# Kernel optimization log

Hardware: AMD Instinct MI355X
Metric: run time of the kernel (lower is better)

The kernel has to match this reference:

```python
import math
import jax, jax.numpy as jnp
from jax import lax
import numpy as np

D_MODEL = 1024
BATCH = 32
SEQ = 256
DEPTH = 1
DEC_BATCH = 8
DEC_SEQ = 1024
PAST_LEN = 256

GRID_W = 64
A_WIDTH = D_MODEL // 2
B_WIDTH = D_MODEL - A_WIDTH
H_A = 4
DV_A = A_WIDTH // H_A
DK_A = DV_A // 2
H_B = 4
DV_B = B_WIDTH // H_B
DK_B = DV_B // 2
GATE_RANK = 16
GATE_NORM = 16.0
GLA_CHUNK = 64
D_FF = 4 * D_MODEL
N_MOD = 6
Q_BLOCK = 128
ROPE_BASE = 10000.0
EPS = 1e-6


def rmsnorm(x, g):
    xf = x.astype(jnp.float32)
    y = xf * lax.rsqrt(jnp.mean(xf * xf, axis=-1, keepdims=True) + EPS)
    return (y * g.astype(jnp.float32)).astype(x.dtype)


def rope_1d(x, pos):
    half = x.shape[-1] // 2
    inv = ROPE_BASE ** (-jnp.arange(half, dtype=jnp.float32) / half)
    ang = pos.astype(jnp.float32)[:, None] * inv[None, :]
    cos, sin = jnp.cos(ang).astype(x.dtype), jnp.sin(ang).astype(x.dtype)
    x1, x2 = x[..., :half], x[..., half:]
    return jnp.concatenate([x1 * cos - x2 * sin, x1 * sin + x2 * cos], axis=-1)


def rope2d(x, row_pos, col_pos):
    d = x.shape[-1] // 2
    return jnp.concatenate([rope_1d(x[..., :d], row_pos), rope_1d(x[..., d:], col_pos)], axis=-1)


def diff_attention(q1, q2, k1, k2, v, lam):
    B, H, Lq, d = q1.shape
    nb = Lq // Q_BLOCK
    scale = d ** -0.5

    def to_blocks(q):
        return jnp.moveaxis(q.reshape(B, H, nb, Q_BLOCK, d), 2, 0)

    def one_block(qs):
        a1, a2 = qs
        s1 = jnp.einsum('bhqd,bhkd->bhqk', a1, k1).astype(jnp.float32) * scale
        s2 = jnp.einsum('bhqd,bhkd->bhqk', a2, k2).astype(jnp.float32) * scale
        p = jax.nn.softmax(s1, axis=-1) - lam * jax.nn.softmax(s2, axis=-1)
        return jnp.einsum('bhqk,bhkv->bhqv', p.astype(v.dtype), v)

    o = lax.map(one_block, (to_blocks(q1), to_blocks(q2)))
    return jnp.moveaxis(o, 0, 2).reshape(B, H, Lq, v.shape[-1])


def gla_scan(q, k, v, g, s0):
    B, H, L, dk = q.shape
    dv = v.shape[-1]
    n = L // GLA_CHUNK

    def chunks(t):
        return jnp.moveaxis(t.astype(jnp.float32).reshape(B, H, n, GLA_CHUNK, t.shape[-1]), 2, 0)

    causal = jnp.tril(jnp.ones((GLA_CHUNK, GLA_CHUNK), dtype=bool))[:, :, None]

    def step(S, inp):
        qc, kc, vc, gc = inp
        b = jnp.cumsum(gc, axis=-2)
        o_inter = jnp.einsum('bhtk,bhkv->bhtv', qc * jnp.exp(b), S)
        diff = b[..., :, None, :] - b[..., None, :, :]
        decay = jnp.where(causal, jnp.exp(jnp.where(causal, diff, 0.0)), 0.0)
        att = jnp.einsum('bhtk,bhsk,bhtsk->bhts', qc, kc, decay)
        o = o_inter + jnp.einsum('bhts,bhsv->bhtv', att, vc)
        b_last = b[..., -1:, :]
        S_new = jnp.exp(b_last)[..., 0, :, None] * S + jnp.einsum('bhsk,bhsv->bhkv', kc * jnp.exp(b_last - b), vc)
        return S_new, o

    S_fin, o = lax.scan(step, s0.astype(jnp.float32), (chunks(q), chunks(k), chunks(v), chunks(g)))
    return jnp.moveaxis(o, 0, 2).reshape(B, H, L, dv), S_fin


def adaln(cvec, lw):
    m = jax.nn.silu(cvec) @ lw['w_ada'] + lw['b_ada']
    return [t[:, None, :] for t in jnp.split(m, N_MOD, axis=-1)]


def token_mixers(h, lw, lam_init, pos, ctx_k, ctx_v, s0_f, s0_b):
    B, L, _ = h.shape
    sizes = [H_A * 2 * DK_A, H_A * 2 * DK_A, H_A * DV_A, H_B * DK_B, H_B * DK_B,
             H_B * DV_B, H_B * DV_B, GATE_RANK, GATE_RANK]
    cuts = [int(s) for s in np.cumsum(sizes)[:-1]]
    qa, ka, va, qb, kb, vb, rb, glf, glb = jnp.split(h @ lw['w_in'], cuts, axis=-1)

    def heads(t, nh):
        return t.reshape(B, L, nh, -1).transpose(0, 2, 1, 3)

    qa, ka, va = heads(qa, H_A), heads(ka, H_A), heads(va, H_A)
    q1, q2, k1, k2 = qa[..., :DK_A], qa[..., DK_A:], ka[..., :DK_A], ka[..., DK_A:]
    if pos is not None:
        row_pos, col_pos = pos
        q1, q2, k1, k2 = (rope2d(t, row_pos, col_pos) for t in (q1, q2, k1, k2))
    own_k = jnp.concatenate([k1, k2], axis=-1)
    if ctx_k is not None:
        keys = jnp.concatenate([ctx_k, own_k], axis=2)
        values = jnp.concatenate([ctx_v, va], axis=2)
    else:
        keys, values = own_k, va
    f32 = jnp.float32
    lam = (jnp.exp(jnp.sum(lw['lam_q1'].astype(f32) * lw['lam_k1'].astype(f32)))
           - jnp.exp(jnp.sum(lw['lam_q2'].astype(f32) * lw['lam_k2'].astype(f32))) + lam_init)
    o_a = diff_attention(q1, q2, keys[..., :DK_A], keys[..., DK_A:], values, lam)
    o_a = rmsnorm(o_a, lw['diff_norm']) * (1.0 - lam_init)
    o_a = o_a.transpose(0, 2, 1, 3).reshape(B, L, H_A * DV_A)

    qb = heads(qb, H_B) * (DK_B ** -0.5)
    kb, vb = heads(kb, H_B), heads(vb, H_B)
    g_f = heads(jax.nn.log_sigmoid((glf @ lw['w_gate_fwd'] + lw['b_gate_fwd']).astype(f32)) / GATE_NORM, H_B)
    g_b = heads(jax.nn.log_sigmoid((glb @ lw['w_gate_bwd'] + lw['b_gate_bwd']).astype(f32)) / GATE_NORM, H_B)
    if s0_f is None:
        s0_f = jnp.zeros((B, H_B, DK_B, DV_B), f32)
        s0_b = jnp.zeros((B, H_B, DK_B, DV_B), f32)
    o_f, s_f = gla_scan(qb, kb, vb, g_f, s0_f)
    flip = lambda t: jnp.flip(t, axis=2)
    o_b, s_b = gla_scan(flip(qb), flip(kb), flip(vb), flip(g_b), s0_b)
    o_g = rmsnorm(o_f + flip(o_b), lw['gla_norm'])
    o_g = (o_g.transpose(0, 2, 1, 3).reshape(B, L, H_B * DV_B) * jax.nn.silu(rb.astype(f32))).astype(h.dtype)

    out = jnp.concatenate([o_a, o_g], axis=-1) @ lw['w_out']
    return out, (own_k, va, s_f, s_b)


def layer(x, cvec, lw, lam_init, pos, ctx_k, ctx_v, s0_f, s0_b):
    shift1, scale1, gate1, shift2, scale2, gate2 = adaln(cvec, lw)
    h = rmsnorm(x, lw['norm_attn_pre']) * (1.0 + scale1) + shift1
    mix, ctx_tensors = token_mixers(h, lw, lam_init, pos, ctx_k, ctx_v, s0_f, s0_b)
    x = x + gate1 * rmsnorm(mix, lw['norm_attn_post'])
    h2 = rmsnorm(x, lw['norm_mlp_pre']) * (1.0 + scale2) + shift2
    f = jnp.square(jax.nn.relu(h2 @ lw['w_mlp1'])) @ lw['w_mlp2']
    x = x + gate2 * rmsnorm(f, lw['norm_mlp_post'])
    return x, ctx_tensors


def setup_inputs(seed: int = 0) -> dict:
    key = jax.random.key(seed)
    ks = jax.random.split(key, 32)
    nrm = lambda k, shape, s=1.0: jax.random.normal(k, shape, jnp.float32) * s
    gain = lambda k: 1.0 + nrm(k, (DEPTH, D_MODEL), 0.05)
    in_cols = 2 * H_A * 2 * DK_A + H_A * DV_A + 2 * H_B * DK_B + 2 * H_B * DV_B + 2 * GATE_RANK
    return {
        "x_prompt": nrm(ks[0], (BATCH, SEQ, D_MODEL)),
        "x_sample": nrm(ks[1], (DEC_BATCH, DEC_SEQ, D_MODEL)),
        "c": nrm(ks[2], (DEC_BATCH, D_MODEL)),
        "cache_k": nrm(ks[3], (DEC_BATCH, DEPTH, H_A, PAST_LEN, 2 * DK_A)),
        "cache_v": nrm(ks[4], (DEC_BATCH, DEPTH, H_A, PAST_LEN, DV_A)),
        "state_fwd": nrm(ks[5], (DEC_BATCH, DEPTH, H_B, DK_B, DV_B), 0.5),
        "state_bwd": nrm(ks[6], (DEC_BATCH, DEPTH, H_B, DK_B, DV_B), 0.5),
        "c_ctx": nrm(ks[7], (D_MODEL,)),
        "w_ada": nrm(ks[8], (DEPTH, D_MODEL, N_MOD * D_MODEL), 0.5 * D_MODEL ** -0.5),
        "b_ada": nrm(ks[9], (DEPTH, N_MOD * D_MODEL), 0.02),
        "norm_attn_pre": gain(ks[10]),
        "norm_attn_post": gain(ks[11]),
        "norm_mlp_pre": gain(ks[12]),
        "norm_mlp_post": gain(ks[13]),
        "w_in": nrm(ks[14], (DEPTH, D_MODEL, in_cols), D_MODEL ** -0.5),
        "w_gate_fwd": nrm(ks[15], (DEPTH, GATE_RANK, H_B * DK_B), GATE_RANK ** -0.5),
        "b_gate_fwd": nrm(ks[16], (DEPTH, H_B * DK_B), 0.1),
        "w_gate_bwd": nrm(ks[17], (DEPTH, GATE_RANK, H_B * DK_B), GATE_RANK ** -0.5),
        "b_gate_bwd": nrm(ks[18], (DEPTH, H_B * DK_B), 0.1),
        "lam_q1": nrm(ks[19], (DEPTH, DK_A), 0.1),
        "lam_k1": nrm(ks[20], (DEPTH, DK_A), 0.1),
        "lam_q2": nrm(ks[21], (DEPTH, DK_A), 0.1),
        "lam_k2": nrm(ks[22], (DEPTH, DK_A), 0.1),
        "diff_norm": 1.0 + nrm(ks[23], (DEPTH, DV_A), 0.05),
        "gla_norm": 1.0 + nrm(ks[24], (DEPTH, DV_B), 0.05),
        "w_out": nrm(ks[25], (DEPTH, D_MODEL, D_MODEL), D_MODEL ** -0.5),
        "w_mlp1": nrm(ks[26], (DEPTH, D_MODEL, D_FF), D_MODEL ** -0.5),
        "w_mlp2": nrm(ks[27], (DEPTH, D_FF, D_MODEL), D_FF ** -0.5),
    }


def reference(x_prompt, x_sample, c, cache_k, cache_v, state_fwd, state_bwd, c_ctx,
              w_ada, b_ada, norm_attn_pre, norm_attn_post, norm_mlp_pre, norm_mlp_post,
              w_in, w_gate_fwd, b_gate_fwd, w_gate_bwd, b_gate_bwd,
              lam_q1, lam_k1, lam_q2, lam_k2, diff_norm, gla_norm, w_out, w_mlp1, w_mlp2):
    n_lat = x_sample.shape[1]
    ROWS = n_lat // GRID_W
    row_pos = jnp.repeat(jnp.arange(ROWS, dtype=jnp.int32), GRID_W)
    col_pos = jnp.arange(ROWS * GRID_W, dtype=jnp.int32) % GRID_W
    pos = (row_pos, col_pos)

    y_prompt, y_sample = x_prompt, x_sample
    new_k, new_v, new_sf, new_sb = [], [], [], []
    for l in range(DEPTH):
        lw = {
            'w_ada': w_ada[l], 'b_ada': b_ada[l],
            'norm_attn_pre': norm_attn_pre[l], 'norm_attn_post': norm_attn_post[l],
            'norm_mlp_pre': norm_mlp_pre[l], 'norm_mlp_post': norm_mlp_post[l],
            'w_in': w_in[l], 'w_gate_fwd': w_gate_fwd[l], 'b_gate_fwd': b_gate_fwd[l],
            'w_gate_bwd': w_gate_bwd[l], 'b_gate_bwd': b_gate_bwd[l],
            'lam_q1': lam_q1[l], 'lam_k1': lam_k1[l], 'lam_q2': lam_q2[l], 'lam_k2': lam_k2[l],
            'diff_norm': diff_norm[l], 'gla_norm': gla_norm[l], 'w_out': w_out[l],
            'w_mlp1': w_mlp1[l], 'w_mlp2': w_mlp2[l],
        }
        lam_init = 0.8 - 0.6 * math.exp(-0.3 * l)
        y_prompt, (k_c, v_c, s_f, s_b) = layer(y_prompt, c_ctx[None, :], lw, lam_init,
                                                None, None, None, None, None)
        new_k.append(k_c)
        new_v.append(v_c)
        new_sf.append(s_f)
        new_sb.append(s_b)
        y_sample, _ = layer(y_sample, c, lw, lam_init, pos,
                            cache_k[:, l], cache_v[:, l], state_fwd[:, l], state_bwd[:, l])
    new_cache_k = jnp.stack(new_k, axis=1)
    new_cache_v = jnp.stack(new_v, axis=1)
    new_state_fwd = jnp.stack(new_sf, axis=1)
    new_state_bwd = jnp.stack(new_sb, axis=1)
    return (y_prompt, y_sample, new_cache_k, new_cache_v, new_state_fwd, new_state_bwd)
```

## Files before the change

kernel.hip:

```cpp
#include <hip/hip_runtime.h>
#include <hip/hip_cooperative_groups.h>
#include <cstdio>
#include <cstdint>
#include <cmath>
namespace cg = cooperative_groups;
namespace pg8 {
#define PG8_LAS __attribute__((address_space(3)))
typedef unsigned short bf16_t;
typedef short bf16x8 __attribute__((ext_vector_type(8)));
typedef float f32x4 __attribute__((ext_vector_type(4)));
typedef unsigned u32x4 __attribute__((ext_vector_type(4)));
constexpr int BM = 256, BK = 64, HALF = 128, HTB = HALF * BK * 2  , STAGE_BYTES = 8 * HTB, NXCD = 8, WGM = 8;

__host__ __device__ __forceinline__ int lds_byte(int r, int c) { const int st = (r >> 4) * 2 + (c >> 5), rr = r & 15, cc = c & 31, ob = rr * 64 + cc * 2; return st * 1024 + (ob ^ (((ob >> 9) & 1) << 5)); }
__host__ __device__ __forceinline__ void stage_rc(int b, int& R, int& C) { const int st = b / 1024, sb = b % 1024, swz = sb ^ (((sb >> 9) & 1) << 5); R = (st >> 1) * 16 + swz / 64; C = (st & 1) * 32 + (swz % 64) / 2; }
__host__ __device__ __forceinline__ int perm32(int rho) { const int n = rho >> 4, i = rho & 15; return 8 * (i >> 2) + 4 * n + (i & 3); }

struct Unit { int pm, pn; };
struct Gemm { const bf16_t* A; const bf16_t* Bt; int M, N, K; };

struct StaticOrder {
    int nM, nN, nwg, G, c;
    __host__ __device__ void init(int M, int N, int G_, int c_) { nM = M / BM; nN = N / BM; nwg = nM * nN; G = G_; c = c_; }
    __host__ __device__ bool next(int i, Unit& u) const {
// ... 200 lines not shown
#define MFMA16(a, b, c) __builtin_amdgcn_mfma_f32_16x16x32_bf16((a), (b), (c), 0, 0, 0)

namespace pg8 {
struct EpiF32 {
    static constexpr bool PERM = true, AFTER_DRAIN = false;
    float* O; int ldc;
    __device__ __forceinline__ void operator()(const f32x4 (&acc)[2][2][4][2], const Unit& u, int wr, int wc, int fr, int fq) const {
#pragma unroll
        for (int ai = 0; ai < 2; ++ai)
#pragma unroll
            for (int m = 0; m < 4; ++m) { float* rp = O + (size_t)(u.pm * BM + ai * HALF + wr * 64 + m * 16 + fr) * ldc + u.pn * BM + wc * 32 + 8 * fq;
#pragma unroll
                for (int bj = 0; bj < 2; ++bj) { *(f32x4*)(rp + bj * HALF) = acc[ai][bj][m][0]; *(f32x4*)(rp + bj * HALF + 4) = acc[ai][bj][m][1]; } }
    }
};
struct EpiRelu2 {
    static constexpr bool PERM = true, AFTER_DRAIN = false;
    bf16_t* O; int ldc;
    __device__ __forceinline__ void operator()(const f32x4 (&acc)[2][2][4][2], const Unit& u, int wr, int wc, int fr, int fq) const {
#pragma unroll
        for (int ai = 0; ai < 2; ++ai)
#pragma unroll
            for (int m = 0; m < 4; ++m) { bf16_t* rp = O + (size_t)(u.pm * BM + ai * HALF + wr * 64 + m * 16 + fr) * ldc + u.pn * BM + wc * 32 + 8 * fq;
#pragma unroll
                for (int bj = 0; bj < 2; ++bj) { f32x4 a = acc[ai][bj][m][0], b = acc[ai][bj][m][1];
#pragma unroll
                    for (int j = 0; j < 4; ++j) { a[j] = a[j] > 0.f ? a[j] * a[j] : 0.f; b[j] = b[j] > 0.f ? b[j] * b[j] : 0.f; }
                    u32x4 w; w.x = cvt_pk_bf16(a[0], a[1]); w.y = cvt_pk_bf16(a[2], a[3]); w.z = cvt_pk_bf16(b[0], b[1]); w.w = cvt_pk_bf16(b[2], b[3]);
                    *(u32x4*)(rp + bj * HALF) = w; } }
    }
};
struct EpiInProj {
    static constexpr bool PERM = false, AFTER_DRAIN = false;
    bf16_t* P; float* GATE; float* newk; float* newv; const float* COS; const float* SIN;
    __device__ __forceinline__ void operator()(const f32x4 (&acc)[2][2][4][2], const Unit& u, int wr, int wc, int fr, int fq) const {
        typedef unsigned u32x2 __attribute__((ext_vector_type(2)));
        const int pn = u.pn;
#pragma unroll
        for (int ai = 0; ai < 2; ++ai)
#pragma unroll
            for (int m = 0; m < 4; ++m) {
                const int row = u.pm * BM + ai * HALF + wr * 64 + m * 16 + fr;
                const bool samp = row >= 8192;
                const int t = (row - 8192) & 1023;
#pragma unroll
                for (int bj = 0; bj < 2; ++bj) {
                    const int col0 = pn * BM + bj * HALF + wc * 32 + 4 * fq;
                    f32x4 v0 = acc[ai][bj][m][0], v1 = acc[ai][bj][m][1];
                    if (pn < 4 && samp) {
                        const int pos = ((col0 >> 5) & 1) ? (t & 63) : (t >> 6);
                        const f32x4 cs = *(const f32x4*)(COS + pos * 16 + 4 * fq), sn = *(const f32x4*)(SIN + pos * 16 + 4 * fq);
                        const f32x4 o0 = v0 * cs - v1 * sn, o1 = v0 * sn + v1 * cs; v0 = o0; v1 = o1;
                    }
                    if (pn == 12) {
                        if (bj == 0 && wc == 0) { *(f32x4*)(GATE + (size_t)row * 32 + 4 * fq) = v0; *(f32x4*)(GATE + (size_t)row * 32 + 16 + 4 * fq) = v1; }
                    } else {
                        bf16_t* pp = P + (size_t)row * 3328 + col0;
                        u32x2 w0, w1; w0.x = cvt_pk_bf16(v0[0], v0[1]); w0.y = cvt_pk_bf16(v0[2], v0[3]); w1.x = cvt_pk_bf16(v1[0], v1[1]); w1.y = cvt_pk_bf16(v1[2], v1[3]);
                        *(u32x2*)pp = w0; *(u32x2*)(pp + 16) = w1;
                        if (!samp && pn >= 2 && pn < 6) {
                            const int cc = (col0 - 512) & 511, hh = cc >> 7, dd = cc & 127;
                            float* op = (pn < 4 ? newk : newv) + ((size_t)((row >> 8) * 4 + hh) * 256 + (row & 255)) * 128 + dd;
                            *(f32x4*)op = v0; *(f32x4*)(op + 16) = v1;
                        }
                    }
                }
            }
    }
};
}

__device__ __forceinline__ void p0_transpose_item(const float* __restrict__ W, int K, int N, bf16* WT, LAS float* scr, int item, int lane) {
    const int nblk = N / 32, kb = item / nblk, nb = item % nblk, k0 = 64 * kb, n0 = 32 * nb;
#pragma unroll 8
    for (int i = 0; i < 32; ++i) { const int kk = 2 * i + (lane >> 5); scr[kk * 33 + (lane & 31)] = W[(size_t)(k0 + kk) * N + n0 + (lane & 31)]; }
    asm volatile("s_waitcnt lgkmcnt(0)" ::: "memory");
    const int c = lane & 7;
#pragma unroll
    for (int j = 0; j < 4; ++j) { const int n = (lane >> 3) + 8 * j; const LAS float* s = scr + (8 * c) * 33 + n;
        v4u o; o.x = pk2(s[0 * 33], s[1 * 33]); o.y = pk2(s[2 * 33], s[3 * 33]); o.z = pk2(s[4 * 33], s[5 * 33]); o.w = pk2(s[6 * 33], s[7 * 33]);
        *(v4u*)(WT + (size_t)(n0 + n) * K + k0 + 8 * c) = o; }
    asm volatile("s_waitcnt lgkmcnt(0)" ::: "memory");
}
__device__ __forceinline__ void sincos_tab(float ang, float& s, float& c) {
    const double x = (double)ang; const double k = rint(x * 0.15915494309189535);
    double r = fma(-k, 6.283185307179586, x); r = fma(-k, 2.4492935982947064e-16, r);
    const double r2 = r * r; double ts = 1.0, tc = 1.0, ss = 1.0, cc = 1.0;
#pragma unroll
    for (int n = 1; n <= 13; ++n) { tc *= -r2 * (1.0 / (double)((2 * n - 1) * (2 * n))); cc += tc; ts *= -r2 * (1.0 / (double)((2 * n) * (2 * n + 1))); ss += ts; }
    s = (float)(r * ss); c = (float)cc;
}
__device__ __forceinline__ void phase0(const Params& p, LAS unsigned char* lds) {
    const int tid = threadIdx.x, lane = tid & 63, wave = __builtin_amdgcn_readfirstlane(tid >> 6);
    unsigned char* ws = p.ws;
    float* MOD = (float*)(ws + WS_MOD);
    {
        LAS float* Ssil = (LAS float*)lds; LAS float* part = (LAS float*)(lds + 36864);
        bool have = false;
        for (int j = blockIdx.x; j < 96; j += gridDim.x) {
            if (!have) {
                for (int i = tid; i < 9 * 1024; i += NTHR) { const int r = i >> 10, k = i & 1023; const float v = (r == 0) ? p.c_ctx[k] : p.c[(r - 1) * 1024 + k]; Ssil[i] = v / (1.f + __expf(-v)); }
                __syncthreads(); have = true;
            }
            float a0 = 0.f, a1 = 0.f, a2 = 0.f, a3 = 0.f, a4 = 0.f, a5 = 0.f, a6 = 0.f, a7 = 0.f, a8 = 0.f;
            const int col = 64 * j + lane, k0 = wave * 128;
            const float* wp = p.w_ada + (size_t)k0 * 6144 + col;
#pragma unroll 8
            for (int kk = 0; kk < 128; ++kk) {
                const float w = wp[(size_t)kk * 6144]; const LAS float* sp = Ssil + k0 + kk;
// ... 7 lines not shown
                for (int w = 0; w < 8; ++w) s += part[w * 576 + i];
                MOD[r * 6144 + 64 * j + ci] = s; }
            __syncthreads();
        }
        __syncthreads();
    }
    if (blockIdx.x == gridDim.x - 1) {
        float* COS = (float*)(ws + WS_ROPE); float* SIN = COS + 1024;
        for (int i = tid; i < 1024; i += NTHR) { const int pos = i >> 4, fi = i & 15; const float inv = exp2f(-(float)fi * (13.287712379549449f / 16.f));
            float s, c; sincos_tab((float)pos * inv, s, c); COS[i] = c; SIN[i] = s; }
    }
    {
        LAS float* scr = (LAS float*)(lds + wave * 16384);
        const int gw = blockIdx.x * NWAVES + wave, NGW = gridDim.x * NWAVES;
        constexpr int I_IN = 16 * 97, I_O = 16 * 32, I_1 = 16 * 128, I_2 = 64 * 32, NIT = I_IN + I_O + I_1 + I_2;
        for (int it = gw; it < NIT; it += NGW) {
            int r = it;
            if (r < I_IN) { p0_transpose_item(p.w_in, 1024, NPROJ, (bf16*)(ws + WS_WIN), scr, r, lane); continue; } r -= I_IN;
            if (r < I_O) { p0_transpose_item(p.w_out, 1024, 1024, (bf16*)(ws + WS_WOUT), scr, r, lane); continue; } r -= I_O;
            if (r < I_1) { p0_transpose_item(p.w_mlp1, 1024, 4096, (bf16*)(ws + WS_W1), scr, r, lane); continue; } r -= I_1;
            p0_transpose_item(p.w_mlp2, 4096, 1024, (bf16*)(ws + WS_W2), scr, r, lane);
        }
    }
    {
        const int gt = blockIdx.x * NTHR + tid, NGT = gridDim.x * NTHR;
        v4u* zp = (v4u*)(ws + WS_WIN + (size_t)NPROJ * 1024 * 2);
        for (int i = gt; i < (NPP - NPROJ) * 1024 * 2 / 16; i += NGT) zp[i] = (v4u){0u, 0u, 0u, 0u};
        const f32x4* ck = (const f32x4*)p.cache_k; const f32x4* cv = (const f32x4*)p.cache_v;
        v2u* ok = (v2u*)(ws + WS_CK); v2u* ov = (v2u*)(ws + WS_CV);
        for (int i = gt; i < 262144; i += NGT) { const f32x4 a = ck[i], b = cv[i]; v2u x, y; x.x = pk2(a[0], a[1]); x.y = pk2(a[2], a[3]); y.x = pk2(b[0], b[1]); y.y = pk2(b[2], b[3]); ok[i] = x; ov[i] = y; }
    }
}

__device__ __forceinline__ void phase1(const Params& p) {
    const int tid = threadIdx.x, lane = tid & 63, wave = tid >> 6;
    const float* MOD = (const float*)(p.ws + WS_MOD); bf16* XN = (bf16*)(p.ws + WS_XN);
    const int gw = blockIdx.x * NWAVES + wave, NGW = gridDim.x * NWAVES;
    for (int row = gw; row < M; row += NGW) {
        const float* xr = row < MP ? p.xp + (size_t)row * D : p.xs + (size_t)(row - MP) * D;
        const int r = row < MP ? 0 : 1 + ((row - MP) >> 10);
        f32x4 v[4]; float s2 = 0.f;
#pragma unroll
        for (int j = 0; j < 4; ++j) { v[j] = ((const f32x4*)xr)[lane + 64 * j]; s2 += (v[j][0] * v[j][0] + v[j][1] * v[j][1]) + (v[j][2] * v[j][2] + v[j][3] * v[j][3]); }
        const float rstd = 1.0f / sqrtf(wave_sum(s2) * (1.f / D) + EPS);
        const float* mr = MOD + r * 6144;
#pragma unroll
        for (int j = 0; j < 4; ++j) { const int q = lane + 64 * j;
            const f32x4 g = ((const f32x4*)p.g_attn_pre)[q], sh = ((const f32x4*)mr)[q], sc = ((const f32x4*)(mr + 1024))[q];
            const f32x4 h = (v[j] * rstd * g) * (sc + 1.0f) + sh;
            v2u w; w.x = pk2(h[0], h[1]); w.y = pk2(h[2], h[3]); ((v2u*)(XN + (size_t)row * D))[q] = w; }
    }
}

constexpr int KP = 272, VP = 288, KT_BYTES = 64 * KP, VT_BYTES = 64 * VP, ABUF = KT_BYTES + VT_BYTES;
constexpr float CS = 0.125f * 1.4426950408889634f;

__device__ __forceinline__ void att_load(const Params& p, int samp, int b, int h, int t, int tid, v4u (&kr)[2], v4u (&vr)[2]) {
    const bf16* PROJ = (const bf16*)(p.ws + WS_PROJ);
#pragma unroll
    for (int i = 0; i < 2; ++i) {
        const int id = tid + 512 * i, r = id >> 4, ch = id & 15;
        const bf16 *kp, *vp;
        if (samp && t < 4) { const size_t o = ((size_t)(b * 4 + h) * 256 + t * 64 + r) * 128 + ch * 8; kp = (const bf16*)(p.ws + WS_CK) + o; vp = (const bf16*)(p.ws + WS_CV) + o; }
        else { const int row = samp ? (MP + b * 1024 + (t - 4) * 64 + r) : (b * 256 + t * 64 + r); const bf16* rp = PROJ + (size_t)row * NPP + h * 128 + ch * 8; kp = rp + C_KA; vp = rp + C_VA; }
        kr[i] = *(const v4u*)kp; vr[i] = *(const v4u*)vp;
    }
}
__device__ __forceinline__ void att_store(LAS unsigned char* buf, int tid, const v4u (&kr)[2], const v4u (&vr)[2]) {
#pragma unroll
    for (int i = 0; i < 2; ++i) { const int id = tid + 512 * i, r = id >> 4, ch = id & 15;
        *(LAS v4u*)(buf + r * KP + ch * 16) = kr[i]; *(LAS v4u*)(buf + KT_BYTES + r * VP + ch * 16) = vr[i]; }
}
__device__ __forceinline__ void softmax_step(f32x4 (&S)[4], float& m, float& l, f32x4 (&O)[8]) {
    float mx = S[0][0];
#pragma unroll
    for (int kb = 0; kb < 4; ++kb)
#pragma unroll
        for (int r = 0; r < 4; ++r) mx = fmaxf(mx, S[kb][r]);
    mx = fmaxf(mx, __shfl_xor(mx, 16)); mx = fmaxf(mx, __shfl_xor(mx, 32));
    const float mnew = fmaxf(m, mx * CS), alpha = __builtin_amdgcn_exp2f(m - mnew); m = mnew;
    float ps = 0.f;
#pragma unroll
    for (int kb = 0; kb < 4; ++kb)
#pragma unroll
        for (int r = 0; r < 4; ++r) { const float pv = __builtin_amdgcn_exp2f(S[kb][r] * CS - mnew); S[kb][r] = pv; ps += pv; }
    l = l * alpha + ps;
#pragma unroll
    for (int c = 0; c < 8; ++c) O[c] = O[c] * alpha;
}
__device__ __forceinline__ void attn_unit(const Params& p, LAS unsigned char* lds, int samp, int b, int h, int qb, float lam) {
    const int tid = threadIdx.x, lane = tid & 63, wave = __builtin_amdgcn_readfirstlane(tid >> 6), g = lane >> 4, fr = lane & 15;
    const bf16* PROJ = (const bf16*)(p.ws + WS_PROJ);
    const int rowbase = samp ? MP + b * 1024 : b * 256, NT = samp ? 20 : 4;
    const int qrow = rowbase + qb * 128 + wave * 16 + fr;
    bf16x8 Qf[4];
#pragma unroll
    for (int ds = 0; ds < 4; ++ds) Qf[ds] = *(const bf16x8*)(PROJ + (size_t)qrow * NPP + C_QA + h * 128 + 32 * ds + 8 * g);
    f32x4 O1[8], O2[8];
#pragma unroll
    for (int c = 0; c < 8; ++c) { O1[c] = (f32x4){0.f, 0.f, 0.f, 0.f}; O2[c] = (f32x4){0.f, 0.f, 0.f, 0.f}; }
    float m1 = -INFINITY, m2 = -INFINITY, l1 = 0.f, l2 = 0.f;
    v4u kr[2], vr[2];
    att_load(p, samp, b, h, 0, tid, kr, vr);
    att_store(lds, tid, kr, vr);
    __syncthreads();
    for (int t = 0; t < NT; ++t) {
        const LAS unsigned char* Kb = lds + (t & 1) * ABUF; const LAS unsigned char* Vb = Kb + KT_BYTES;
        if (t + 1 < NT) att_load(p, samp, b, h, t + 1, tid, kr, vr);
        f32x4 S1[4], S2[4];
#pragma unroll
        for (int kb = 0; kb < 4; ++kb) {
            const LAS unsigned char* kp = Kb + (16 * kb + fr) * KP + 16 * g;
            const bf16x8 k0 = *(const LAS bf16x8*)kp, k1 = *(const LAS bf16x8*)(kp + 64), k2 = *(const LAS bf16x8*)(kp + 128), k3 = *(const LAS bf16x8*)(kp + 192);
            f32x4 z = (f32x4){0.f, 0.f, 0.f, 0.f};
            S1[kb] = MFMA16(k0, Qf[0], z); S1[kb] = MFMA16(k1, Qf[1], S1[kb]);
            S2[kb] = MFMA16(k2, Qf[2], z); S2[kb] = MFMA16(k3, Qf[3], S2[kb]);
        }
        softmax_step(S1, m1, l1, O1);
        softmax_step(S2, m2, l2, O2);
        bf16x8 P1[2], P2[2];
#pragma unroll
        for (int kk = 0; kk < 2; ++kk) { P1[kk] = pack8(S1[2 * kk], S1[2 * kk + 1]); P2[kk] = pack8(S2[2 * kk], S2[2 * kk + 1]); }
        const LAS unsigned char* vb = Vb + (4 * g + (fr >> 2)) * VP + 8 * (fr & 3);
#pragma unroll
        for (int kk = 0; kk < 2; ++kk)
#pragma unroll
            for (int c = 0; c < 8; ++c) {
                const s16x4 lo = trrd(vb + kk * 32 * VP + c * 32), hi = trrd(vb + kk * 32 * VP + 16 * VP + c * 32);
                const bf16x8 vf = cat4(lo, hi);
                O1[c] = MFMA16(vf, P1[kk], O1[c]); O2[c] = MFMA16(vf, P2[kk], O2[c]);
            }
        if (t + 1 < NT) att_store(lds + ((t + 1) & 1) * ABUF, tid, kr, vr);
        __syncthreads();
    }
    l1 += __shfl_xor(l1, 16); l1 += __shfl_xor(l1, 32); l2 += __shfl_xor(l2, 16); l2 += __shfl_xor(l2, 32);
    const float i1 = 1.0f / l1, i2 = lam / l2; float ss = 0.f;
#pragma unroll
    for (int c = 0; c < 8; ++c) { O1[c] = O1[c] * i1 - O2[c] * i2; ss += (O1[c][0] * O1[c][0] + O1[c][1] * O1[c][1]) + (O1[c][2] * O1[c][2] + O1[c][3] * O1[c][3]); }
    ss += __shfl_xor(ss, 16); ss += __shfl_xor(ss, 32);
    const float rstd = (1.0f / sqrtf(ss * (1.f / 128.f) + EPS)) * 0.8f;
    bf16* A2 = (bf16*)(p.ws + WS_A2) + (size_t)qrow * D + h * 128 + 4 * g;
#pragma unroll
    for (int c = 0; c < 8; ++c) { const f32x4 dn = *(const f32x4*)(p.diff_norm + 16 * c + 4 * g); const f32x4 o = O1[c] * rstd * dn;
        v2u w; w.x = pk2(o[0], o[1]); w.y = pk2(o[2], o[3]); *(v2u*)(A2 + 16 * c) = w; }
}

constexpr int QP = 144, VP2 = 288;
constexpr int GI_QT = 0, GI_KT = 64 * QP, GI_VT = 2 * 64 * QP, GI_WG = GI_VT + 64 * VP2, GI_BG = GI_WG + 4096;
constexpr size_t WS_BL = 27 * MiB + 256 * 1024, WS_VT = WS_XN;
__device__ __forceinline__ float logsig(float x) { return fminf(x, 0.f) - __logf(1.f + __expf(-fabsf(x))); }
__device__ __forceinline__ void gla_decode(int item, int& samp, int& b, int& h, int& dir, int& ch) {
    if (item < 1024) { samp = 1; ch = item & 15; dir = (item >> 4) & 1; h = (item >> 5) & 3; b = item >> 7; }
    else { const int i = item - 1024; samp = 0; ch = i & 3; dir = (i >> 2) & 1; h = (i >> 3) & 3; b = i >> 5; }
}
__device__ __forceinline__ void gla_intra(const Params& p, LAS unsigned char* lds, int item) {
    const int tid = threadIdx.x, lane = tid & 63, wave = __builtin_amdgcn_readfirstlane(tid >> 6), g = lane >> 4, fr = lane & 15;
    int samp, b, h, dir, ch; gla_decode(item, samp, b, h, dir, ch);
    const bf16* PROJ = (const bf16*)(p.ws + WS_PROJ); const float* GATE = (const float*)(p.ws + WS_GATE);
    bf16* OG = (bf16*)(p.ws + (dir ? WS_OGB : WS_OGF));
    bf16* QT = (bf16*)p.out + (size_t)item * 4096; bf16* KH = (bf16*)p.out + (size_t)8388608 + (size_t)item * 4096;
    bf16* VT = (bf16*)(p.ws + WS_VT) + (size_t)item * 8192; float* BLg = (float*)(p.ws + WS_BL) + item * 64;
    const int L = samp ? 1024 : 256, rowbase = samp ? MP + b * 1024 : b * 256;
    LAS float* WgL = (LAS float*)(lds + GI_WG); LAS float* BgL = (LAS float*)(lds + GI_BG);
    {
        const float* wg = dir ? p.wg_b : p.wg_f; const float* bg = dir ? p.bg_b : p.bg_f;
        for (int i = tid; i < 1024; i += NTHR) WgL[i] = wg[(i >> 6) * 256 + h * 64 + (i & 63)];
        if (tid < 64) BgL[tid] = bg[h * 64 + tid];
    }
    const int tpos0 = ch * 64 + lane, tok0 = dir ? (L - 1 - tpos0) : tpos0, row0 = rowbase + tok0;
    const float* gp = GATE + (size_t)row0 * 32 + dir * 16;
    const f32x4 g0 = *(const f32x4*)gp, g1 = *(const f32x4*)(gp + 4), g2 = *(const f32x4*)(gp + 8), g3 = *(const f32x4*)(gp + 12);
    const bf16* rp = PROJ + (size_t)row0 * NPP;
    const v4u qw = *(const v4u*)(rp + C_QB + h * 64 + 8 * wave), kw = *(const v4u*)(rp + C_KB + h * 64 + 8 * wave);
    const v4u vw0 = *(const v4u*)(rp + C_VB + h * 128 + 8 * wave), vw1 = *(const v4u*)(rp + C_VB + h * 128 + 64 + 8 * wave);
    __syncthreads();
    {
        float gl[16] = {g0[0], g0[1], g0[2], g0[3], g1[0], g1[1], g1[2], g1[3], g2[0], g2[1], g2[2], g2[3], g3[0], g3[1], g3[2], g3[3]};
        float x[8];
#pragma unroll
        for (int e = 0; e < 8; ++e) x[e] = BgL[8 * wave + e];
#pragma unroll
        for (int j = 0; j < 16; ++j) { const f32x4 wa = *(const LAS f32x4*)(WgL + j * 64 + 8 * wave), wb = *(const LAS f32x4*)(WgL + j * 64 + 8 * wave + 4);
#pragma unroll
            for (int e = 0; e < 4; ++e) { x[e] += gl[j] * wa[e]; x[4 + e] += gl[j] * wb[e]; } }
        float qf[8], kf[8];
#pragma unroll
        for (int e = 0; e < 4; ++e) { const unsigned a = qw[e], bb = kw[e]; qf[2 * e] = bflo(a); qf[2 * e + 1] = bfhi(a); kf[2 * e] = bflo(bb); kf[2 * e + 1] = bfhi(bb); }
        float qt[8], kt[8];
#pragma unroll
        for (int e = 0; e < 8; ++e) {
            float v = logsig(x[e]) * (1.f / 16.f);
#pragma unroll
            for (int o = 1; o < 64; o <<= 1) { const float u = __shfl_up(v, o); if (lane >= o) v += u; }
            const float blast = __shfl(v, 63);
            qt[e] = qf[e] * 0.125f * __expf(v); kt[e] = kf[e] * __expf(-v);
            KH[(8 * wave + e) * 64 + lane] = (bf16)f2bf(kf[e] * __expf(blast - v));
            if (lane == 63) BLg[8 * wave + e] = __expf(blast);
        }
        v4u w;
        w.x = pk2(qt[0], qt[1]); w.y = pk2(qt[2], qt[3]); w.z = pk2(qt[4], qt[5]); w.w = pk2(qt[6], qt[7]);
        *(LAS v4u*)(lds + GI_QT + lane * QP + 16 * wave) = w; *(v4u*)(QT + lane * 64 + 8 * wave) = w;
        w.x = pk2(kt[0], kt[1]); w.y = pk2(kt[2], kt[3]); w.z = pk2(kt[4], kt[5]); w.w = pk2(kt[6], kt[7]); *(LAS v4u*)(lds + GI_KT + lane * QP + 16 * wave) = w;
        *(LAS v4u*)(lds + GI_VT + lane * VP2 + 16 * wave) = vw0; *(LAS v4u*)(lds + GI_VT + lane * VP2 + 128 + 16 * wave) = vw1;
#pragma unroll
        for (int e = 0; e < 4; ++e) {
            VT[(8 * wave + 2 * e) * 64 + lane] = (bf16)(vw0[e] & 0xffffu); VT[(8 * wave + 2 * e + 1) * 64 + lane] = (bf16)(vw0[e] >> 16);
            VT[(64 + 8 * wave + 2 * e) * 64 + lane] = (bf16)(vw1[e] & 0xffffu); VT[(64 + 8 * wave + 2 * e + 1) * 64 + lane] = (bf16)(vw1[e] >> 16);
        }
    }
    __syncthreads();
    {
        const int a = wave >> 1, half = wave & 1;
        f32x4 at[4];
#pragma unroll
        for (int sb = 0; sb < 4; ++sb) {
            at[sb] = (f32x4){0.f, 0.f, 0.f, 0.f};
            if (sb <= a) {
#pragma unroll
                for (int ks = 0; ks < 2; ++ks) { const bf16x8 kfr = *(const LAS bf16x8*)(lds + GI_KT + (16 * sb + fr) * QP + 64 * ks + 16 * g);
                    const bf16x8 qfr = *(const LAS bf16x8*)(lds + GI_QT + (16 * a + fr) * QP + 64 * ks + 16 * g);
                    at[sb] = MFMA16(kfr, qfr, at[sb]); }
                if (sb == a) {
#pragma unroll
                    for (int r = 0; r < 4; ++r) if (4 * g + r > fr) at[sb][r] = 0.f; }
            }
        }
        const bf16x8 pa0 = pack8(at[0], at[1]), pa1 = pack8(at[2], at[3]);
#pragma unroll
// ... 46 lines not shown
    }
}
__device__ __forceinline__ void gla_chain(const Params& p, LAS unsigned char* lds, int samp, int b, int h, int dir) {
    const int tid = threadIdx.x, lane = tid & 63, g = lane >> 4, fr = lane & 15, c = __builtin_amdgcn_readfirstlane(tid >> 6);
    const int L = samp ? 1024 : 256, NC = L / 64, rowbase = samp ? MP + b * 1024 : b * 256;
    const int item0 = samp ? (((b * 4 + h) * 2 + dir) * 16) : (1024 + ((b * 4 + h) * 2 + dir) * 4);
    bf16* ogb = (bf16*)p.out + (size_t)(dir ? 25165824 : 16777216);
    const int tstep = dir ? -512 : 512;
    f32x4 S[4];
    if (samp) { const float* st = (dir ? p.state_b : p.state_f) + (size_t)(b * 4 + h) * 64 * 128 + 16 * c + fr;
#pragma unroll
        for (int kb = 0; kb < 4; ++kb)
#pragma unroll
            for (int r = 0; r < 4; ++r) S[kb][r] = st[(16 * kb + 4 * g + r) * 128]; }
    else {
#pragma unroll
        for (int kb = 0; kb < 4; ++kb) S[kb] = (f32x4){0.f, 0.f, 0.f, 0.f}; }
    int oidx = (rowbase + (dir ? (L - 1) : 0)) * 512 + 4 * g * tstep + h * 128 + 16 * c + fr;
    GbRegs R0, R1;
    gb_ld(p, R0, item0, c, g, fr, tid); gb_ld(p, R1, item0 + 1, c, g, fr, tid);
    for (int ch = 0; ch < NC; ch += 2) {
        { gb_st(lds, R0, tid); __syncthreads(); const v4u a0 = R0.vt0, a1 = R0.vt1;
          if (ch + 2 < NC) gb_ld(p, R0, item0 + ch + 2, c, g, fr, tid);
          gb_step(lds, S, a0, a1, ogb, oidx, tstep, g, fr); oidx += 64 * tstep; }
        { gb_st(lds + GB_SLOT, R1, tid); __syncthreads(); const v4u a0 = R1.vt0, a1 = R1.vt1;
          if (ch + 3 < NC) gb_ld(p, R1, item0 + ch + 3, c, g, fr, tid);
          gb_step(lds + GB_SLOT, S, a0, a1, ogb, oidx, tstep, g, fr); oidx += 64 * tstep; }
    }
    __syncthreads();
    if (!samp) {
        float* so = p.out + (dir ? O_SB : O_SF) + (size_t)(b * 4 + h) * 64 * 128 + 16 * c + fr;
#pragma unroll
        for (int kb = 0; kb < 4; ++kb)
#pragma unroll
            for (int r = 0; r < 4; ++r) so[(16 * kb + 4 * g + r) * 128] = S[kb][r];
    }
}
__device__ __forceinline__ void phase_gla_inter(const Params& p, LAS unsigned char* lds) {
    for (int rep = 0; rep < REP_GLA; ++rep) {
        if (gridDim.x == 256) {
            const int u = blockIdx.x;
            if (u < 64) gla_chain(p, lds, 1, u >> 3, (u >> 1) & 3, u & 1);
            else { for (int v = u - 64; v < 256; v += 192) gla_chain(p, lds, 0, v >> 3, (v >> 1) & 3, v & 1); }
        } else {
            for (int u = blockIdx.x; u < 320; u += gridDim.x) { if (u < 64) gla_chain(p, lds, 1, u >> 3, (u >> 1) & 3, u & 1); else { const int v = u - 64; gla_chain(p, lds, 0, v >> 3, (v >> 1) & 3, v & 1); } }
        }
    }
}

__device__ __forceinline__ void phase3(const Params& p, LAS unsigned char* lds) {
    const int lane = threadIdx.x & 63;
    float lam;
    { const float a = wave_sum(p.lq1[lane] * p.lk1[lane]), b = wave_sum(p.lq2[lane] * p.lk2[lane]); lam = __expf(a) - __expf(b) + 0.2f; }
    for (int it = blockIdx.x; it < 2048; it += gridDim.x) gla_intra(p, lds, it);
    for (int rep = 0; rep < REP_ATT; ++rep) {
    for (int u = blockIdx.x; u < 256; u += gridDim.x) attn_unit(p, lds, 0, u >> 3, (u >> 1) & 3, u & 1, lam);
    for (int u = blockIdx.x; u < 256; u += gridDim.x) attn_unit(p, lds, 1, u >> 5, (u >> 3) & 3, u & 7, lam);
    }
}


__device__ __forceinline__ void phase3b(const Params& p) {
    const int tid = threadIdx.x, lane = tid & 63, wave = tid >> 6;
    const bf16* PROJ = (const bf16*)(p.ws + WS_PROJ); const bf16* OGF = (const bf16*)(p.ws + WS_OGF); const bf16* OGB = (const bf16*)(p.ws + WS_OGB);
    bf16* A2 = (bf16*)(p.ws + WS_A2);
    const int gw = blockIdx.x * NWAVES + wave, NGW = gridDim.x * NWAVES;
    const f32x4 n0 = *(const f32x4*)(p.gla_norm + 8 * (lane & 15)), n1 = *(const f32x4*)(p.gla_norm + 8 * (lane & 15) + 4);
    for (int row = gw; row < M; row += NGW) {
        const v4u a = *(const v4u*)(OGF + (size_t)row * 512 + 8 * lane), bq = *(const v4u*)(OGB + (size_t)row * 512 + 8 * lane);
        const v4u a2 = *(const v4u*)((const bf16*)p.out + (size_t)16777216 + (size_t)row * 512 + 8 * lane), b2 = *(const v4u*)((const bf16*)p.out + (size_t)25165824 + (size_t)row * 512 + 8 * lane);
        const v4u rw = *(const v4u*)(PROJ + (size_t)row * NPP + C_RB + 8 * lane);
        float o[8], rr[8]; float ss = 0.f;
#pragma unroll
        for (int e = 0; e < 4; ++e) { o[2 * e] = (bflo(a[e]) + bflo(bq[e])) + (bflo(a2[e]) + bflo(b2[e])); o[2 * e + 1] = (bfhi(a[e]) + bfhi(bq[e])) + (bfhi(a2[e]) + bfhi(b2[e])); rr[2 * e] = bflo(rw[e]); rr[2 * e + 1] = bfhi(rw[e]); }
#pragma unroll
        for (int e = 0; e < 8; ++e) ss += o[e] * o[e];
        ss += __shfl_xor(ss, 1); ss += __shfl_xor(ss, 2); ss += __shfl_xor(ss, 4); ss += __shfl_xor(ss, 8);
        const float rstd = 1.0f / sqrtf(ss * (1.f / 128.f) + EPS);
        float y[8];
#pragma unroll
        for (int e = 0; e < 8; ++e) { const float nw = e < 4 ? n0[e] : n1[e - 4]; const float sl = rr[e] / (1.f + __expf(-rr[e])); y[e] = o[e] * rstd * nw * sl; }
        v4u w; w.x = pk2(y[0], y[1]); w.y = pk2(y[2], y[3]); w.z = pk2(y[4], y[5]); w.w = pk2(y[6], y[7]);
        *(v4u*)(A2 + (size_t)row * D + 512 + 8 * lane) = w;
    }
}

__device__ __forceinline__ void phase5(const Params& p) {
    const int tid = threadIdx.x, lane = tid & 63, wave = tid >> 6;
    const float* MOD = (const float*)(p.ws + WS_MOD); bf16* XN = (bf16*)(p.ws + WS_XN); const float* MIX = (const float*)(p.ws + WS_MIX);
    const int gw = blockIdx.x * NWAVES + wave, NGW = gridDim.x * NWAVES;
    for (int row = gw; row < M; row += NGW) {
        const float* xr = row < MP ? p.xp + (size_t)row * D : p.xs + (size_t)(row - MP) * D;
        const int r = row < MP ? 0 : 1 + ((row - MP) >> 10);
        const float* mr = MOD + r * 6144;
        f32x4 v[4], mv[4]; float s2 = 0.f;
#pragma unroll
        for (int j = 0; j < 4; ++j) { mv[j] = ((const f32x4*)(MIX + (size_t)row * D))[lane + 64 * j]; v[j] = ((const f32x4*)xr)[lane + 64 * j]; s2 += (mv[j][0] * mv[j][0] + mv[j][1] * mv[j][1]) + (mv[j][2] * mv[j][2] + mv[j][3] * mv[j][3]); }
        const float rstd = 1.0f / sqrtf(wave_sum(s2) * (1.f / D) + EPS);
        float t2 = 0.f;
#pragma unroll
        for (int j = 0; j < 4; ++j) { const int q = lane + 64 * j;
            const f32x4 gp = ((const f32x4*)p.g_attn_post)[q], ga = ((const f32x4*)(mr + 2048))[q];
            v[j] = v[j] + ga * (mv[j] * rstd * gp);
            ((f32x4*)(p.out + O_Y + (size_t)row * D))[q] = v[j];
            t2 += (v[j][0] * v[j][0] + v[j][1] * v[j][1]) + (v[j][2] * v[j][2] + v[j][3] * v[j][3]); }
        const float rstd2 = 1.0f / sqrtf(wave_sum(t2) * (1.f / D) + EPS);
#pragma unroll
// ... 58 lines not shown
        __builtin_amdgcn_s_sleep(1);
        if ((++sp & 255u) == 0u) { if (xb_ld(&bar[XB_TMO])) break; if (sp > XB_SPIN_CAP) { atomicAdd(&bar[XB_TMO], 1u); break; } }
    }
    nloc = mine > 0u ? mine : 1u; nx = cnt > 0u ? cnt : 1u;
}

__device__ __forceinline__ void xcd_barrier(const XcdBarrier& b) {
    asm volatile("s_waitcnt vmcnt(0)" ::: "memory");
    __syncthreads();
    if (threadIdx.x == 0) {
        unsigned* bar = b.bar;
        __builtin_amdgcn_s_waitcnt(0);
        unsigned nloc = b.st[0], nx = b.st[1];
        if (nloc == 0u) { xcd_barrier_complete(bar, b.x, nloc, nx); b.st[0] = nloc; b.st[1] = nx; }
        const unsigned old = xb_add(&bar[XB_XSUB(b.x)], 1u);
        const unsigned gen = old / nloc;
        if (old + 1u == (gen + 1u) * nloc) {
            __builtin_amdgcn_fence(__ATOMIC_RELEASE, "agent");
            asm volatile("s_waitcnt vmcnt(0)" ::: "memory");
            const unsigned og = xb_add(&bar[XB_TOP], 1u);
            const unsigned tg = og / nx;
            if (og + 1u == (tg + 1u) * nx) xb_add(&bar[XB_TOPGEN], 1u);
            else XB_SPIN(xb_ld(&bar[XB_TOPGEN]) == tg, bar);
            __builtin_amdgcn_fence(__ATOMIC_ACQUIRE, "agent");
            xb_add(&bar[XB_XGEN(b.x)], 1u);
            asm volatile("s_waitcnt vmcnt(0)" ::: "memory");
        } else {
            XB_SPIN(xb_ld(&bar[XB_XGEN(b.x)]) == gen, bar);
            __builtin_amdgcn_fence(__ATOMIC_ACQUIRE, "agent");
            asm volatile("s_waitcnt vmcnt(0)" ::: "memory");
        }
    }
    __syncthreads();
}

constexpr int N_PHASES = 9;
__global__ void __launch_bounds__(NTHR, 2) fwd_megakernel(Params p) {
    extern __shared__ __attribute__((aligned(16))) unsigned char lds_raw[];
    LAS unsigned char* lds = (LAS unsigned char*)lds_raw;
    cg::grid_group grid = cg::this_grid();
    unsigned char* ws = p.ws;
    const int lo = p.ph_lo, hi = p.ph_hi;
    for (int u = threadIdx.x; u < 64; u += NTHR) ((LAS unsigned*)(lds + 131072))[u] = 0u;
    __syncthreads();
    XcdBarrier bar = xcd_barrier_post((unsigned*)ws + 4096, (volatile LAS unsigned*)(lds + 131072));
#define IN(k) (lo <= (k) && (k) < hi)
#ifndef REP_SYNC
#define REP_SYNC 1
#endif
#define SEAM(k) do { if (IN(k) && IN((k) + 1)) { for (int rs = 0; rs < REP_SYNC; ++rs) { if (USE_CG_SYNC || p.ph_lo == 12345) grid.sync(); else xcd_barrier(bar); } } } while (0)
    if (IN(0)) { for (int rep = 0; rep < REP_P0; ++rep) { phase0(p, lds); __syncthreads(); } } SEAM(0);
    if (IN(1)) { phase1(p); } SEAM(1);
    if (IN(2)) _Pragma("unroll") for (int rep = 0; rep < REP_P2; ++rep) {
        pg8::Gemm gm{(const bf16*)(ws + WS_XN), (const bf16*)(ws + WS_WIN), M, NPP, D}; pg8::StaticOrder S; S.init(M, NPP, gridDim.x, (int)blockIdx.x);
        pg8::EpiInProj E{(bf16*)(ws + WS_PROJ), (float*)(ws + WS_GATE), p.out + O_NK, p.out + O_NV, (const float*)(ws + WS_ROPE), (const float*)(ws + WS_ROPE) + 1024};
        pg8::gemm_phase<pg8::EpiInProj, pg8::StaticOrder, true, true>(lds, gm, S, E);
    } SEAM(2);
    if (IN(3)) { phase3(p, lds); } SEAM(3);
    if (IN(4)) { phase_gla_inter(p, lds); if (IN(5)) xcd_barrier(bar); phase3b(p); } SEAM(4);
    if (IN(5)) _Pragma("unroll") for (int rep = 0; rep < REP_P5; ++rep) {
        pg8::Gemm gm{(const bf16*)(ws + WS_A2), (const bf16*)(ws + WS_WOUT), M, D, D}; pg8::StaticOrder S; S.init(M, D, gridDim.x, (int)blockIdx.x);
        pg8::EpiF32 E{(float*)(ws + WS_MIX), D};
        pg8::gemm_phase<pg8::EpiF32, pg8::StaticOrder, true, true>(lds, gm, S, E);
    } SEAM(5);
    if (IN(6)) { phase5(p); } SEAM(6);
    if (IN(7)) _Pragma("unroll") for (int rep = 0; rep < REP_P7; ++rep) {
        pg8::Gemm gm{(const bf16*)(ws + WS_XN), (const bf16*)(ws + WS_W1), M, FF, D}; pg8::StaticOrder S; S.init(M, FF, gridDim.x, (int)blockIdx.x);
        pg8::EpiRelu2 E{(bf16*)(ws + WS_H), FF};
        pg8::gemm_phase<pg8::EpiRelu2, pg8::StaticOrder, true, true>(lds, gm, S, E);
    } SEAM(7);
    if (IN(8)) _Pragma("unroll") for (int rep = 0; rep < REP_P8; ++rep) {
        pg8::Gemm gm{(const bf16*)(ws + WS_H), (const bf16*)(ws + WS_W2), M, D, FF}; pg8::StaticOrder S; S.init(M, D, gridDim.x, (int)blockIdx.x);
        pg8::EpiF32 E{(float*)(ws + WS_F), D};
        pg8::gemm_phase<pg8::EpiF32, pg8::StaticOrder, true, true>(lds, gm, S, E);
    } SEAM(8);
    if (IN(9)) { phase8(p); }
#undef IN
#undef SEAM
}

extern "C" void kernel_launch(void* const* d_in, const int* in_sizes, int n_in, void* d_out, int out_size, void* d_ws, size_t ws_size, hipStream_t stream) {
    static int grid = 0;
    if (grid == 0) {
        int dev = 0, cus = 0, per_cu = 0;
        hipGetDevice(&dev); hipDeviceGetAttribute(&cus, hipDeviceAttributeMultiprocessorCount, dev);
        if (hipFuncSetAttribute((const void*)fwd_megakernel, hipFuncAttributeMaxDynamicSharedMemorySize, LDS_BYTES) != hipSuccess) { fprintf(stderr, "hipFuncSetAttribute failed\n"); }
        if (hipOccupancyMaxActiveBlocksPerMultiprocessor(&per_cu, (const void*)fwd_megakernel, NTHR, LDS_BYTES) != hipSuccess || per_cu < 1) { fprintf(stderr, "occupancy query: %d\n", per_cu); per_cu = 1; }
        (void)hipGetLastError();
        grid = cus * 1;
        if (grid <= 0) grid = 256;
    }
    if (hipMemsetAsync(d_ws, 0, 65536, stream) != hipSuccess) fprintf(stderr, "memset failed\n");
    Params p{};
    const float* const* in = (const float* const*)d_in;
    p.xp = in[0]; p.xs = in[1]; p.c = in[2]; p.cache_k = in[3]; p.cache_v = in[4]; p.state_f = in[5]; p.state_b = in[6]; p.c_ctx = in[7]; p.w_ada = in[8]; p.b_ada = in[9];
    p.g_attn_pre = in[10]; p.g_attn_post = in[11]; p.g_mlp_pre = in[12]; p.g_mlp_post = in[13]; p.w_in = in[14]; p.wg_f = in[15]; p.bg_f = in[16]; p.wg_b = in[17]; p.bg_b = in[18];
    p.lq1 = in[19]; p.lk1 = in[20]; p.lq2 = in[21]; p.lk2 = in[22]; p.diff_norm = in[23]; p.gla_norm = in[24]; p.w_out = in[25]; p.w_mlp1 = in[26]; p.w_mlp2 = in[27];
    p.out = (float*)d_out; p.ws = (unsigned char*)d_ws;
#if MK_N_LAUNCHES == 1
    p.ph_lo = 0; p.ph_hi = N_PHASES + 1;
    void* args[] = {&p};
    hipError_t e = hipLaunchCooperativeKernel((const void*)fwd_megakernel, dim3(grid), dim3(NTHR), args, LDS_BYTES, stream);
    if (e != hipSuccess) fprintf(stderr, "cooperative launch failed: %s (grid %d)\n", hipGetErrorString(e), grid);
#else
    for (int k = 0; k <= N_PHASES; ++k) { p.ph_lo = k; p.ph_hi = k + 1; hipLaunchKernelGGL(fwd_megakernel, dim3(grid), dim3(NTHR), LDS_BYTES, stream, p); }
#endif
}
```

Measured before the change: 769.4 us.

## Split gate projection out of input GEMM and prefetch GLA intra-chunk inputs

The input projection GEMM now covers only 3072 columns, dropping the 256-wide tile that held just 32 useful gate columns. Those columns are computed by a small dedicated MFMA kernel that splits K across waves and reduces the partial sums through LDS. The GLA intra-chunk phase now loads the gate weights and biases for every direction and head into LDS once, instead of reloading them per item. It also software-pipelines the per-item global loads so the next item's inputs are fetched while the current one computes. The trade-offs are a larger LDS footprint and extra register pressure from holding two items' inputs.

```diff
diff --git a/kernel.hip b/kernel.hip
--- a/kernel.hip
+++ b/kernel.hip
@@ -276,9 +276,7 @@
                         const f32x4 cs = *(const f32x4*)(COS + pos * 16 + 4 * fq), sn = *(const f32x4*)(SIN + pos * 16 + 4 * fq);
                         const f32x4 o0 = v0 * cs - v1 * sn, o1 = v0 * sn + v1 * cs; v0 = o0; v1 = o1;
                     }
-                    if (pn == 12) {
-                        if (bj == 0 && wc == 0) { *(f32x4*)(GATE + (size_t)row * 32 + 4 * fq) = v0; *(f32x4*)(GATE + (size_t)row * 32 + 16 + 4 * fq) = v1; }
-                    } else {
+                    {
                         bf16_t* pp = P + (size_t)row * 3328 + col0;
                         u32x2 w0, w1; w0.x = cvt_pk_bf16(v0[0], v0[1]); w0.y = cvt_pk_bf16(v0[2], v0[3]); w1.x = cvt_pk_bf16(v1[0], v1[1]); w1.y = cvt_pk_bf16(v1[2], v1[3]);
                         *(u32x2*)pp = w0; *(u32x2*)(pp + 16) = w1;
@@ -392,6 +390,34 @@
     }
 }
 
+__device__ __forceinline__ void gate_gemm(const Params& p, LAS unsigned char* lds) {
+    const int tid = threadIdx.x, lane = tid & 63, wave = __builtin_amdgcn_readfirstlane(tid >> 6), g = lane >> 4, fr = lane & 15;
+    const bf16* XN = (const bf16*)(p.ws + WS_XN); const bf16* Wt = (const bf16*)(p.ws + WS_WIN) + (size_t)3072 * 1024; float* GATE = (float*)(p.ws + WS_GATE);
+    for (int rb64 = blockIdx.x; rb64 < M / 64; rb64 += gridDim.x) {
+        const int row0 = rb64 * 64, k0 = 128 * wave;
+        f32x4 acc[4][2];
+#pragma unroll
+        for (int rb = 0; rb < 4; ++rb) { acc[rb][0] = (f32x4){0.f, 0.f, 0.f, 0.f}; acc[rb][1] = (f32x4){0.f, 0.f, 0.f, 0.f}; }
+#pragma unroll
+        for (int ks = 0; ks < 4; ++ks) {
+            const bf16x8 b0 = *(const bf16x8*)(Wt + (size_t)fr * 1024 + k0 + 32 * ks + 8 * g), b1 = *(const bf16x8*)(Wt + (size_t)(16 + fr) * 1024 + k0 + 32 * ks + 8 * g);
+#pragma unroll
+            for (int rb = 0; rb < 4; ++rb) { const bf16x8 a = *(const bf16x8*)(XN + (size_t)(row0 + 16 * rb + fr) * 1024 + k0 + 32 * ks + 8 * g);
+                acc[rb][0] = MFMA16(b0, a, acc[rb][0]); acc[rb][1] = MFMA16(b1, a, acc[rb][1]); }
+        }
+#pragma unroll
+        for (int rb = 0; rb < 4; ++rb)
+#pragma unroll
+            for (int cb = 0; cb < 2; ++cb) *(LAS f32x4*)(lds + ((wave * 8 + rb * 2 + cb) * 64 + lane) * 16) = acc[rb][cb];
+        __syncthreads();
+        { const int rc = tid >> 6; f32x4 s = *(const LAS f32x4*)(lds + (rc * 64 + lane) * 16);
+#pragma unroll
+            for (int w = 1; w < 8; ++w) s = s + *(const LAS f32x4*)(lds + ((w * 8 + rc) * 64 + lane) * 16);
+            *(f32x4*)(GATE + (size_t)(row0 + 16 * (rc >> 1) + fr) * 32 + 16 * (rc & 1) + 4 * g) = s; }
+        __syncthreads();
+    }
+}
+
 constexpr int KP = 272, VP = 288, KT_BYTES = 64 * KP, VT_BYTES = 64 * VP, ABUF = KT_BYTES + VT_BYTES;
 constexpr float CS = 0.125f * 1.4426950408889634f;
 
@@ -486,34 +512,35 @@
 }
 
 constexpr int QP = 144, VP2 = 288;
-constexpr int GI_QT = 0, GI_KT = 64 * QP, GI_VT = 2 * 64 * QP, GI_WG = GI_VT + 64 * VP2, GI_BG = GI_WG + 4096;
+constexpr int GI_QT = 0, GI_KT = 64 * QP, GI_VT = 2 * 64 * QP, GI_WG = GI_VT + 64 * VP2, GI_BG = GI_WG + 32768;
 constexpr size_t WS_BL = 27 * MiB + 256 * 1024, WS_VT = WS_XN;
 __device__ __forceinline__ float logsig(float x) { return fminf(x, 0.f) - __logf(1.f + __expf(-fabsf(x))); }
 __device__ __forceinline__ void gla_decode(int item, int& samp, int& b, int& h, int& dir, int& ch) {
     if (item < 1024) { samp = 1; ch = item & 15; dir = (item >> 4) & 1; h = (item >> 5) & 3; b = item >> 7; }
     else { const int i = item - 1024; samp = 0; ch = i & 3; dir = (i >> 2) & 1; h = (i >> 3) & 3; b = i >> 5; }
 }
-__device__ __forceinline__ void gla_intra(const Params& p, LAS unsigned char* lds, int item) {
+struct GiIn { f32x4 g0, g1, g2, g3; v4u qw, kw, vw0, vw1; };
+__device__ __forceinline__ void gi_load(const Params& p, int item, GiIn& I) {
+    const int tid = threadIdx.x, lane = tid & 63, wave = __builtin_amdgcn_readfirstlane(tid >> 6);
+    int samp, b, h, dir, ch; gla_decode(item, samp, b, h, dir, ch);
+    const bf16* PROJ = (const bf16*)(p.ws + WS_PROJ); const float* GATE = (const float*)(p.ws + WS_GATE);
+    const int L = samp ? 1024 : 256, rowbase = samp ? MP + b * 1024 : b * 256;
+    const int tpos0 = ch * 64 + lane, tok0 = dir ? (L - 1 - tpos0) : tpos0, row0 = rowbase + tok0;
+    const float* gp = GATE + (size_t)row0 * 32 + dir * 16;
+    I.g0 = *(const f32x4*)gp; I.g1 = *(const f32x4*)(gp + 4); I.g2 = *(const f32x4*)(gp + 8); I.g3 = *(const f32x4*)(gp + 12);
+    const bf16* rp = PROJ + (size_t)row0 * NPP;
+    I.qw = *(const v4u*)(rp + C_QB + h * 64 + 8 * wave); I.kw = *(const v4u*)(rp + C_KB + h * 64 + 8 * wave);
+    I.vw0 = *(const v4u*)(rp + C_VB + h * 128 + 8 * wave); I.vw1 = *(const v4u*)(rp + C_VB + h * 128 + 64 + 8 * wave);
+}
+__device__ __forceinline__ void gla_intra(const Params& p, LAS unsigned char* lds, int item, const GiIn& I) {
     const int tid = threadIdx.x, lane = tid & 63, wave = __builtin_amdgcn_readfirstlane(tid >> 6), g = lane >> 4, fr = lane & 15;
     int samp, b, h, dir, ch; gla_decode(item, samp, b, h, dir, ch);
-    const bf16* PROJ = (const bf16*)(p.ws + WS_PROJ); const float* GATE = (const float*)(p.ws + WS_GATE);
     bf16* OG = (bf16*)(p.ws + (dir ? WS_OGB : WS_OGF));
     bf16* QT = (bf16*)p.out + (size_t)item * 4096; bf16* KH = (bf16*)p.out + (size_t)8388608 + (size_t)item * 4096;
     bf16* VT = (bf16*)(p.ws + WS_VT) + (size_t)item * 8192; float* BLg = (float*)(p.ws + WS_BL) + item * 64;
     const int L = samp ? 1024 : 256, rowbase = samp ? MP + b * 1024 : b * 256;
-    LAS float* WgL = (LAS float*)(lds + GI_WG); LAS float* BgL = (LAS float*)(lds + GI_BG);
-    {
-        const float* wg = dir ? p.wg_b : p.wg_f; const float* bg = dir ? p.bg_b : p.bg_f;
-        for (int i = tid; i < 1024; i += NTHR) WgL[i] = wg[(i >> 6) * 256 + h * 64 + (i & 63)];
-        if (tid < 64) BgL[tid] = bg[h * 64 + tid];
-    }
-    const int tpos0 = ch * 64 + lane, tok0 = dir ? (L - 1 - tpos0) : tpos0, row0 = rowbase + tok0;
-    const float* gp = GATE + (size_t)row0 * 32 + dir * 16;
-    const f32x4 g0 = *(const f32x4*)gp, g1 = *(const f32x4*)(gp + 4), g2 = *(const f32x4*)(gp + 8), g3 = *(const f32x4*)(gp + 12);
-    const bf16* rp = PROJ + (size_t)row0 * NPP;
-    const v4u qw = *(const v4u*)(rp + C_QB + h * 64 + 8 * wave), kw = *(const v4u*)(rp + C_KB + h * 64 + 8 * wave);
-    const v4u vw0 = *(const v4u*)(rp + C_VB + h * 128 + 8 * wave), vw1 = *(const v4u*)(rp + C_VB + h * 128 + 64 + 8 * wave);
-    __syncthreads();
+    LAS float* WgL = (LAS float*)(lds + GI_WG) + (dir * 4 + h) * 1024; LAS float* BgL = (LAS float*)(lds + GI_BG) + (dir * 4 + h) * 64;
+    const f32x4 g0 = I.g0, g1 = I.g1, g2 = I.g2, g3 = I.g3; const v4u qw = I.qw, kw = I.kw, vw0 = I.vw0, vw1 = I.vw1;
     {
         float gl[16] = {g0[0], g0[1], g0[2], g0[3], g1[0], g1[1], g1[2], g1[3], g2[0], g2[1], g2[2], g2[3], g3[0], g3[1], g3[2], g3[3]};
         float x[8];
@@ -666,7 +693,22 @@
     const int lane = threadIdx.x & 63;
     float lam;
     { const float a = wave_sum(p.lq1[lane] * p.lk1[lane]), b = wave_sum(p.lq2[lane] * p.lk2[lane]); lam = __expf(a) - __expf(b) + 0.2f; }
-    for (int it = blockIdx.x; it < 2048; it += gridDim.x) gla_intra(p, lds, it);
+    {
+        const int tid = threadIdx.x;
+        LAS float* WgL = (LAS float*)(lds + GI_WG); LAS float* BgL = (LAS float*)(lds + GI_BG);
+        for (int i = tid; i < 8192; i += NTHR) { const int dh = i >> 10, j = (i >> 6) & 15, k = i & 63; WgL[i] = ((dh >> 2) ? p.wg_b : p.wg_f)[j * 256 + (dh & 3) * 64 + k]; }
+        { const int dh = tid >> 6, k = tid & 63; BgL[tid] = ((dh >> 2) ? p.bg_b : p.bg_f)[(dh & 3) * 64 + k]; }
+        GiIn IA, IB; const int G = gridDim.x; int it = blockIdx.x;
+        if (it < 2048) gi_load(p, it, IA);
+        __syncthreads();
+        for (; it < 2048; it += 2 * G) {
+            const int it2 = it + G, it3 = it2 + G;
+            if (it2 < 2048) gi_load(p, it2, IB);
+            gla_intra(p, lds, it, IA);
+            if (it3 < 2048) gi_load(p, it3, IA);
+            if (it2 < 2048) gla_intra(p, lds, it2, IB);
+        }
+    }
     for (int rep = 0; rep < REP_ATT; ++rep) {
     for (int u = blockIdx.x; u < 256; u += gridDim.x) attn_unit(p, lds, 0, u >> 3, (u >> 1) & 3, u & 1, lam);
     for (int u = blockIdx.x; u < 256; u += gridDim.x) attn_unit(p, lds, 1, u >> 5, (u >> 3) & 3, u & 7, lam);
@@ -831,9 +873,10 @@
     if (IN(0)) { for (int rep = 0; rep < REP_P0; ++rep) { phase0(p, lds); __syncthreads(); } } SEAM(0);
     if (IN(1)) { phase1(p); } SEAM(1);
     if (IN(2)) _Pragma("unroll") for (int rep = 0; rep < REP_P2; ++rep) {
-        pg8::Gemm gm{(const bf16*)(ws + WS_XN), (const bf16*)(ws + WS_WIN), M, NPP, D}; pg8::StaticOrder S; S.init(M, NPP, gridDim.x, (int)blockIdx.x);
+        pg8::Gemm gm{(const bf16*)(ws + WS_XN), (const bf16*)(ws + WS_WIN), M, 3072, D}; pg8::StaticOrder S; S.init(M, 3072, gridDim.x, (int)blockIdx.x);
         pg8::EpiInProj E{(bf16*)(ws + WS_PROJ), (float*)(ws + WS_GATE), p.out + O_NK, p.out + O_NV, (const float*)(ws + WS_ROPE), (const float*)(ws + WS_ROPE) + 1024};
         pg8::gemm_phase<pg8::EpiInProj, pg8::StaticOrder, true, true>(lds, gm, S, E);
+        gate_gemm(p, lds);
     } SEAM(2);
     if (IN(3)) { phase3(p, lds); } SEAM(3);
     if (IN(4)) { phase_gla_inter(p, lds); if (IN(5)) xcd_barrier(bar); phase3b(p); } SEAM(4);
```

New measurement: 754.4 us. Within noise of the previous version (-2.0%).
